# Kernel optimization log

Hardware: AMD Instinct MI355X
Metric: run time of the kernel (lower is better)

The kernel has to match this reference:

```python
import math
import jax
import jax.numpy as jnp
from jax import lax

D_MODEL = 1024
BATCH = 1
SEQ = 16384
DEPTH = 2

GRID_W = 64
CTX_LEN = 256
N_EVEN = (DEPTH + 1) // 2
N_ODD = DEPTH // 2
D_S5 = D_MODEL // 2
S5_GROUP = 16
S5_GROUPS = D_S5 // S5_GROUP
S5_STATE = 64
DT_MIN = 0.001
DT_MAX = 0.1
D_POOL = D_MODEL - D_S5
POOL_WINDOWS = (2, 4, 8, 16)
POOL_GROUP = D_POOL // len(POOL_WINDOWS)
HEAD_DIM = 64
N_HEADS = D_MODEL // HEAD_DIM
N_KV_HEADS = N_HEADS // 4
KV_GROUP = N_HEADS // N_KV_HEADS
D_ATTN = N_HEADS * HEAD_DIM
D_KV = N_KV_HEADS * HEAD_DIM
ROPE_AXIS_DIM = HEAD_DIM // 2
ROPE_THETA = 10000.0
Q_BLOCK = 128
D_FF = 4 * D_MODEL
N_MOD = 6
EPS = 1e-6


F32 = jnp.float32


def rmsnorm(x, g):
    xf = x.astype(F32)
    y = xf * lax.rsqrt(jnp.mean(jnp.square(xf), axis=-1, keepdims=True) + EPS) * g.astype(F32)
    return y.astype(x.dtype)


def modulate(h, shift, scale):
    return h * (1.0 + scale) + shift


def sq_relu_mlp(h, w1, w2):
    return jnp.square(jax.nn.relu(h @ w1)) @ w2


def axial_rope_tables(row_ids, col_ids):
    inv_freq = ROPE_THETA ** (-jnp.arange(0, ROPE_AXIS_DIM, 2, dtype=F32) / ROPE_AXIS_DIM)
    ang_r = row_ids[:, None] * inv_freq[None, :]
    ang_c = col_ids[:, None] * inv_freq[None, :]
    return (jnp.cos(ang_r), jnp.sin(ang_r), jnp.cos(ang_c), jnp.sin(ang_c))


def rope_1d(x, cos, sin):
    half = x.shape[-1] // 2
    x1, x2 = x[..., :half], x[..., half:]
    cos = cos[None, :, None, :].astype(x.dtype)
    sin = sin[None, :, None, :].astype(x.dtype)
    return jnp.concatenate([x1 * cos - x2 * sin, x1 * sin + x2 * cos], axis=-1)


def apply_axial_rope(x, rope):
    xr = rope_1d(x[..., :ROPE_AXIS_DIM], rope[0], rope[1])
    xc = rope_1d(x[..., ROPE_AXIS_DIM:], rope[2], rope[3])
    return jnp.concatenate([xr, xc], axis=-1)


def s5_discretize(lam_re, lam_im, log_dt, b_re, b_im):
    lam_re = lam_re.astype(F32)
    lam_im = lam_im.astype(F32)
    dt = jnp.exp(log_dt.astype(F32))[:, None]
    mag = jnp.exp(lam_re * dt)
    a_re = mag * jnp.cos(lam_im * dt)
    a_im = mag * jnp.sin(lam_im * dt)
    den = lam_re * lam_re + lam_im * lam_im
    f_re = ((a_re - 1.0) * lam_re + a_im * lam_im) / den
    f_im = (a_im * lam_re - (a_re - 1.0) * lam_im) / den
    b_re = b_re.astype(F32)
    b_im = b_im.astype(F32)
    bb_re = f_re[..., None] * b_re - f_im[..., None] * b_im
    bb_im = f_re[..., None] * b_im + f_im[..., None] * b_re
    return a_re, a_im, bb_re, bb_im


def complex_affine_combine(e1, e2):
    a1r, a1i, b1r, b1i = e1
    a2r, a2i, b2r, b2i = e2
    return (a2r * a1r - a2i * a1i,
            a2r * a1i + a2i * a1r,
            a2r * b1r - a2i * b1i + b2r,
            a2r * b1i + a2i * b1r + b2i)


def diag_scan(a_re, a_im, b_re, b_im, s0_re, s0_im, reverse):
    first = -1 if reverse else 0
    b_re = b_re.at[:, first].add(a_re * s0_re - a_im * s0_im)
    b_im = b_im.at[:, first].add(a_re * s0_im + a_im * s0_re)
    A_re = jnp.broadcast_to(a_re, b_re.shape)
    A_im = jnp.broadcast_to(a_im, b_im.shape)
    _, _, h_re, h_im = lax.associative_scan(complex_affine_combine, (A_re, A_im, b_re, b_im),
                                            reverse=reverse, axis=1)
    last = 0 if reverse else -1
    return h_re, h_im, h_re[:, last], h_im[:, last]


def s5_readout(h_re, h_im, c_re, c_im):
    return (jnp.einsum('blgp,gcp->blgc', h_re, c_re.astype(F32))
            - jnp.einsum('blgp,gcp->blgc', h_im, c_im.astype(F32)))


def s5_mixer(u, uc, lam_re, lam_im, log_dt, b_re, b_im, c_re, c_im, d, glu_w, ctx_out):
    dtype = u.dtype
    bsz, n_lat = u.shape[:2]
    n_ctx = uc.shape[1]
    ug = u.astype(F32).reshape(bsz, n_lat, S5_GROUPS, S5_GROUP)
    ugc = uc.astype(F32).reshape(bsz, n_ctx, S5_GROUPS, S5_GROUP)
    dg = d.astype(F32).reshape(S5_GROUPS, S5_GROUP)
    y = ug * dg
    yc = ugc * dg
    zero = jnp.zeros((bsz, S5_GROUPS, S5_STATE), F32)
    for dr in range(2):
        rev = dr == 1
        a_re, a_im, bb_re, bb_im = s5_discretize(lam_re[dr], lam_im[dr], log_dt[dr], b_re[dr], b_im[dr])
        bc_re = jnp.einsum('blgc,gpc->blgp', ugc, bb_re)
        bc_im = jnp.einsum('blgc,gpc->blgp', ugc, bb_im)
        hc_re, hc_im, s_re, s_im = diag_scan(a_re, a_im, bc_re, bc_im, zero, zero, rev)
        bl_re = jnp.einsum('blgc,gpc->blgp', ug, bb_re)
        bl_im = jnp.einsum('blgc,gpc->blgp', ug, bb_im)
        hl_re, hl_im, _, _ = diag_scan(a_re, a_im, bl_re, bl_im, s_re, s_im, rev)
        y = y + s5_readout(hl_re, hl_im, c_re[dr], c_im[dr])
        if ctx_out:
            yc = yc + s5_readout(hc_re, hc_im, c_re[dr], c_im[dr])

    def glu(z):
        z = jax.nn.gelu(z)
        zz = z @ glu_w.astype(F32)
        return (zz[..., :D_S5] * jax.nn.sigmoid(zz[..., D_S5:])).astype(dtype)

    y_out = glu(y.reshape(bsz, n_lat, D_S5))
    yc_out = glu(yc.reshape(bsz, n_ctx, D_S5)) if ctx_out else None
    return y_out, yc_out


def centred_pool_residual(u, window):
    n = u.shape[1]
    lo = window // 2
    hi = window - 1 - lo
    csum = jnp.concatenate([jnp.zeros_like(u[:, :1]), jnp.cumsum(u, axis=1)], axis=1)
    t = jnp.arange(n)
    start = jnp.clip(t - lo, 0, n)
    end = jnp.clip(t + hi + 1, 0, n)
    count = (end - start).astype(u.dtype)
    mean = (jnp.take(csum, end, axis=1) - jnp.take(csum, start, axis=1)) / count[None, :, None]
    return mean - u


def pool_mixer(u, w, scale):
    dtype = u.dtype
    uf = u.astype(F32)
    outs = []
    for gi, window in enumerate(POOL_WINDOWS):
        seg = uf[..., gi * POOL_GROUP:(gi + 1) * POOL_GROUP]
        outs.append(centred_pool_residual(seg, window) @ w[gi].astype(F32))
    return (jnp.concatenate(outs, axis=-1) * scale.astype(F32)).astype(dtype)


def even_mixer(h, hc, w_in, w_out, lam_re, lam_im, log_dt, b_re, b_im, c_re, c_im, d, glu_w,
               pw, pscale, ctx_out):
    u = h @ w_in
    uc = hc @ w_in
    ya, yac = s5_mixer(u[..., :D_S5], uc[..., :D_S5], lam_re, lam_im, log_dt, b_re, b_im,
                       c_re, c_im, d, glu_w, ctx_out)
    yb = pool_mixer(u[..., D_S5:], pw, pscale)
    y = jnp.concatenate([ya, yb], axis=-1) @ w_out
    if ctx_out:
        ybc = pool_mixer(uc[..., D_S5:], pw, pscale)
        yc = jnp.concatenate([yac, ybc], axis=-1) @ w_out
    else:
        yc = None
    return y, yc


def gqa_attend(q, k, v):
    s = jnp.einsum('bqkgd,bskd->bkgqs', q, k, preferred_element_type=F32) * (HEAD_DIM ** -0.5)
    p = jax.nn.softmax(s, axis=-1).astype(v.dtype)
    return jnp.einsum('bkgqs,bskd->bqkgd', p, v)


def attention_mixer(h, hc, w_qkv, w_out, qn, kn, rope, ctx_out):
    bsz, n_lat = h.shape[:2]
    n_ctx = hc.shape[1]

    def project(z, n):
        qkv = z @ w_qkv
        q = rmsnorm(qkv[..., :D_ATTN].reshape(bsz, n, N_HEADS, HEAD_DIM), qn)
        k = rmsnorm(qkv[..., D_ATTN:D_ATTN + D_KV].reshape(bsz, n, N_KV_HEADS, HEAD_DIM), kn)
        v = qkv[..., D_ATTN + D_KV:].reshape(bsz, n, N_KV_HEADS, HEAD_DIM)
        return q, k, v

    q, k, v = project(h, n_lat)
    q = apply_axial_rope(q, rope)
    k = apply_axial_rope(k, rope)
    qc, kc, vc = project(hc, n_ctx)
    k_all = jnp.concatenate([kc, k], axis=1)
    v_all = jnp.concatenate([vc, v], axis=1)
    nb = n_lat // Q_BLOCK
    qb = jnp.moveaxis(q.reshape(bsz, nb, Q_BLOCK, N_KV_HEADS, KV_GROUP, HEAD_DIM), 1, 0)
    ob = lax.map(lambda qi: gqa_attend(qi, k_all, v_all), qb)
    y = jnp.moveaxis(ob, 0, 1).reshape(bsz, n_lat, D_ATTN) @ w_out
    if ctx_out:
        oc = gqa_attend(qc.reshape(bsz, n_ctx, N_KV_HEADS, KV_GROUP, HEAD_DIM), kc, vc)
        yc = oc.reshape(bsz, n_ctx, D_ATTN) @ w_out
    else:
        yc = None
    return y, yc


def setup_inputs(seed: int = 0) -> dict:
    key = jax.random.key(seed)
    ks = jax.random.split(key, 32)
    nrm = jax.random.normal
    G, P, GC = S5_GROUPS, S5_STATE, S5_GROUP
    return {
        "x": nrm(ks[0], (BATCH, SEQ, D_MODEL), F32),
        "c": nrm(ks[1], (BATCH, D_MODEL), F32),
        "ctx": nrm(ks[2], (BATCH, CTX_LEN, D_MODEL), F32),
        "c_ctx": nrm(ks[3], (D_MODEL,), F32),
        "ada_w": nrm(ks[4], (DEPTH, D_MODEL, N_MOD * D_MODEL), F32) * D_MODEL ** -0.5,
        "ada_b": nrm(ks[5], (DEPTH, N_MOD * D_MODEL), F32) * 0.01,
        "norm_g": 1.0 + 0.02 * nrm(ks[6], (DEPTH, 4, D_MODEL), F32),
        "mlp_w1": nrm(ks[7], (DEPTH, D_MODEL, D_FF), F32) * D_MODEL ** -0.5,
        "mlp_w2": nrm(ks[8], (DEPTH, D_FF, D_MODEL), F32) * D_FF ** -0.5,
        "mix_in_w": nrm(ks[9], (N_EVEN, D_MODEL, D_S5 + D_POOL), F32) * D_MODEL ** -0.5,
        "mix_out_w": nrm(ks[10], (N_EVEN, D_S5 + D_POOL, D_MODEL), F32) * (D_S5 + D_POOL) ** -0.5,
        "s5_lambda_re": -0.5 + 0.01 * nrm(ks[11], (N_EVEN, 2, G, P), F32),
        "s5_lambda_im": jnp.pi * jnp.arange(P, dtype=F32) + 0.01 * nrm(ks[12], (N_EVEN, 2, G, P), F32),
        "s5_log_dt": jax.random.uniform(ks[13], (N_EVEN, 2, G), F32, math.log(DT_MIN), math.log(DT_MAX)),
        "s5_b_re": nrm(ks[14], (N_EVEN, 2, G, P, GC), F32) * (2 * GC) ** -0.5,
        "s5_b_im": nrm(ks[15], (N_EVEN, 2, G, P, GC), F32) * (2 * GC) ** -0.5,
        "s5_c_re": nrm(ks[16], (N_EVEN, 2, G, GC, P), F32) * P ** -0.5,
        "s5_c_im": nrm(ks[17], (N_EVEN, 2, G, GC, P), F32) * P ** -0.5,
        "s5_d": nrm(ks[18], (N_EVEN, D_S5), F32),
        "s5_glu_w": nrm(ks[19], (N_EVEN, D_S5, 2 * D_S5), F32) * D_S5 ** -0.5,
        "pool_w": nrm(ks[20], (N_EVEN, len(POOL_WINDOWS), POOL_GROUP, POOL_GROUP), F32) * POOL_GROUP ** -0.5,
        "pool_scale": 1.0 + 0.1 * nrm(ks[21], (N_EVEN, D_POOL), F32),
        "attn_qkv_w": nrm(ks[22], (N_ODD, D_MODEL, D_ATTN + 2 * D_KV), F32) * D_MODEL ** -0.5,
        "attn_out_w": nrm(ks[23], (N_ODD, D_ATTN, D_MODEL), F32) * D_ATTN ** -0.5,
        "attn_q_norm": 1.0 + 0.02 * nrm(ks[24], (N_ODD, HEAD_DIM), F32),
        "attn_k_norm": 1.0 + 0.02 * nrm(ks[25], (N_ODD, HEAD_DIM), F32),
    }


def reference(x, c, ctx, c_ctx, ada_w, ada_b, norm_g, mlp_w1, mlp_w2, mix_in_w, mix_out_w,
              s5_lambda_re, s5_lambda_im, s5_log_dt, s5_b_re, s5_b_im, s5_c_re, s5_c_im, s5_d,
              s5_glu_w, pool_w, pool_scale, attn_qkv_w, attn_out_w, attn_q_norm, attn_k_norm):
    n_lat = x.shape[1]
    rows = n_lat // GRID_W
    row_ids = jnp.repeat(jnp.arange(rows), GRID_W).astype(F32)
    col_ids = jnp.tile(jnp.arange(GRID_W), rows).astype(F32)
# ... rest of the reference not shown
```

## Files before the change

kernel.hip:

```cpp
#include <hip/hip_runtime.h>
#include <hip/hip_cooperative_groups.h>
#include <cstdio>
#include <cstdint>
namespace cg = cooperative_groups;
namespace pg8 {
#define PG8_LAS __attribute__((address_space(3)))
typedef unsigned short bf16_t;
typedef short bf16x8 __attribute__((ext_vector_type(8)));
typedef float f32x4 __attribute__((ext_vector_type(4)));
typedef unsigned u32x4 __attribute__((ext_vector_type(4)));
constexpr int BM = 256, BK = 64, HALF = 128, HTB = HALF * BK * 2  , STAGE_BYTES = 8 * HTB, NXCD = 8, WGM = 8;

__host__ __device__ __forceinline__ int lds_byte(int r, int c) { const int st = (r >> 4) * 2 + (c >> 5), rr = r & 15, cc = c & 31, ob = rr * 64 + cc * 2; return st * 1024 + (ob ^ (((ob >> 9) & 1) << 5)); }
__host__ __device__ __forceinline__ void stage_rc(int b, int& R, int& C) { const int st = b / 1024, sb = b % 1024, swz = sb ^ (((sb >> 9) & 1) << 5); R = (st >> 1) * 16 + swz / 64; C = (st & 1) * 32 + (swz % 64) / 2; }
__host__ __device__ __forceinline__ int perm32(int rho) { const int n = rho >> 4, i = rho & 15; return 8 * (i >> 2) + 4 * n + (i & 3); }

struct Unit { int pm, pn; };
struct Gemm { const bf16_t* A; const bf16_t* Bt; int M, N, K; };

struct StaticOrder {
    int nM, nN, nwg, G, c;
    __host__ __device__ void init(int M, int N, int G_, int c_) { nM = M / BM; nN = N / BM; nwg = nM * nN; G = G_; c = c_; }
    __host__ __device__ bool next(int i, Unit& u) const {
        const long L = (long)i * G + c; if (L >= nwg) return false;
// ... 497 lines not shown
#pragma unroll
        for (int e = 0; e < 8; ++e) acc[e] = 0.f;
        for (int j = 0; j < 128; ++j) { const float wv = wo[(size_t)j * 1024] * sc[j];
#pragma unroll
            for (int e = 0; e < 8; ++e) acc[e] += pw[e * 128 + j] * wv; }
        u32x4 o; o.x = pk2(acc[0], acc[1]); o.y = pk2(acc[2], acc[3]); o.z = pk2(acc[4], acc[5]); o.w = pk2(acc[6], acc[7]);
        *(u32x4*)((bf16*)(p->ws + WS_WOUT) + (size_t)n * 1024 + 512 + gi * 128 + ib * 8) = o;
    }
    for (int id = gt; id < 4096; id += NTH) {
        const float lr = p->in[11][id], li = p->in[12][id], dt = __expf(p->in[13][id >> 6]);
        const float mag = expf(lr * dt), ar = mag * cosf(li * dt), ai = mag * sinf(li * dt);
        const float den = lr * lr + li * li;
        const float fr = ((ar - 1.f) * lr + ai * li) / den, fi = (ai * lr - (ar - 1.f) * li) / den;
        float* A = (float*)(p->ws + WS_S5A); A[2 * id] = ar; A[2 * id + 1] = ai;
        float* BB = (float*)(p->ws + WS_S5BB) + (size_t)id * 32;
        const float* br = p->in[14] + (size_t)id * 16; const float* bi = p->in[15] + (size_t)id * 16;
#pragma unroll
        for (int c = 0; c < 16; ++c) { const float x = br[c], y = bi[c]; BB[c] = fr * x - fi * y; BB[16 + c] = fr * y + fi * x; }
        const int pos = id >> 4, fq = id & 15;
        const float inv = powf(10000.f, -(float)fq / 16.f), ang = (float)pos * inv;
        float* R = (float*)(p->ws + WS_ROPE); R[2 * id] = cosf(ang); R[2 * id + 1] = sinf(ang);
    }
    for (int id = gt; id < 64 * 17 * 64; id += NTH) {
        const int pp = id & 63, d = (id >> 6) % 17, dg = id / (64 * 17);
        const float lr = p->in[11][dg * 64 + pp], li = p->in[12][dg * 64 + pp], e = (float)d * expf(p->in[13][dg]);
        const float mag = expf(lr * e), ang = li * e;
        ((f32x2*)(p->ws + WS_AP))[id] = (f32x2){mag * cosf(ang), mag * sinf(ang)};
    }
}

struct RowP { const float* xlat; const float* xctx; float* olat; float* octx; const bf16* Y; const float* gA; const float* gate;
              const float* gB; const float* shsc; bf16* H; int r0; };
__device__ __forceinline__ void row_phase(const RowP& a, int lane, int wave) {
    const int gw = blockIdx.x * 8 + wave, NGW = gridDim.x * 8;
    for (int r = a.r0 + gw; r < T; r += NGW) {
        const bool isctx = r < NCTX; const int vo = isctx ? 6144 : 0;
        const float* xs = isctx ? a.xctx + (size_t)r * DM : a.xlat + (size_t)(r - NCTX) * DM;
        f32x4 v[4];
#pragma unroll
        for (int j = 0; j < 4; ++j) v[j] = ((const f32x4*)xs)[lane + 64 * j];
        if (a.Y) {
            f32x4 y[4]; float ss = 0.f;
#pragma unroll
            for (int j = 0; j < 4; ++j) { const u32x2 w = ((const u32x2*)(a.Y + (size_t)r * DM))[lane + 64 * j]; y[j] = (f32x4){bflo(w.x), bfhi(w.x), bflo(w.y), bfhi(w.y)};
                ss += (y[j].x * y[j].x + y[j].y * y[j].y) + (y[j].z * y[j].z + y[j].w * y[j].w); }
            const float rstd = rsqrtf(wave_sum(ss) * (1.f / DM) + EPS);
            float* xo = isctx ? a.octx + (size_t)r * DM : a.olat + (size_t)(r - NCTX) * DM;
#pragma unroll
            for (int j = 0; j < 4; ++j) { const f32x4 g = ((const f32x4*)a.gA)[lane + 64 * j], gt = ((const f32x4*)(a.gate + vo))[lane + 64 * j];
                v[j] = v[j] + gt * (y[j] * rstd * g); ((f32x4*)xo)[lane + 64 * j] = v[j]; }
        }
        if (a.H) {
            float ss = 0.f;
#pragma unroll
            for (int j = 0; j < 4; ++j) ss += (v[j].x * v[j].x + v[j].y * v[j].y) + (v[j].z * v[j].z + v[j].w * v[j].w);
            const float rstd = rsqrtf(wave_sum(ss) * (1.f / DM) + EPS);
#pragma unroll
            for (int j = 0; j < 4; ++j) { const f32x4 g = ((const f32x4*)a.gB)[lane + 64 * j], sh = ((const f32x4*)(a.shsc + vo))[lane + 64 * j], sc = ((const f32x4*)(a.shsc + vo + 1024))[lane + 64 * j];
                const f32x4 h = (v[j] * rstd * g) * (sc + 1.f) + sh;
                u32x2 o; o.x = pk2(h.x, h.y); o.y = pk2(h.z, h.w); ((u32x2*)(a.H + (size_t)r * DM))[lane + 64 * j] = o; }
        }
    }
}

__device__ __forceinline__ int s5_row(int dir, int j, int sl) { const int s = j * 64 + sl; return dir == 0 ? s : (j < 4 ? 255 - s : 16895 - s); }
__device__ __forceinline__ void s5_stage_u(const bf16* U, int row, int g, float* ut, int lane) {
    const u32x4* src = (const u32x4*)(U + (size_t)row * DM + g * 16);
    const u32x4 a = src[0], b = src[1];
    f32x4* d = (f32x4*)(ut + lane * 16);
    d[0] = (f32x4){bflo(a.x), bfhi(a.x), bflo(a.y), bfhi(a.y)}; d[1] = (f32x4){bflo(a.z), bfhi(a.z), bflo(a.w), bfhi(a.w)};
    d[2] = (f32x4){bflo(b.x), bfhi(b.x), bflo(b.y), bfhi(b.y)}; d[3] = (f32x4){bflo(b.z), bfhi(b.z), bflo(b.w), bfhi(b.w)};
}
#define S5_LOAD_BB(dir, g) do { const f32x4* bp_ = (const f32x4*)((const float*)(p->ws + WS_S5BB) + (size_t)(((dir) * 32 + (g)) * 64 + lane) * 32); \
    _Pragma("unroll") for (int q_ = 0; q_ < 4; ++q_) { const f32x4 t_ = bp_[q_]; bbr[4 * q_] = t_.x; bbr[4 * q_ + 1] = t_.y; bbr[4 * q_ + 2] = t_.z; bbr[4 * q_ + 3] = t_.w; } \
    _Pragma("unroll") for (int q_ = 0; q_ < 4; ++q_) { const f32x4 t_ = bp_[4 + q_]; bbi[4 * q_] = t_.x; bbi[4 * q_ + 1] = t_.y; bbi[4 * q_ + 2] = t_.z; bbi[4 * q_ + 3] = t_.w; } } while (0)
#define S5_STEP(utrow) do { const f32x4* up_ = (const f32x4*)(utrow); float bur_ = 0.f, bui_ = 0.f; \
    _Pragma("unroll") for (int q_ = 0; q_ < 4; ++q_) { const f32x4 u_ = up_[q_]; \
        bur_ += bbr[4 * q_] * u_.x + bbr[4 * q_ + 1] * u_.y + bbr[4 * q_ + 2] * u_.z + bbr[4 * q_ + 3] * u_.w; \
        bui_ += bbi[4 * q_] * u_.x + bbi[4 * q_ + 1] * u_.y + bbi[4 * q_ + 2] * u_.z + bbi[4 * q_ + 3] * u_.w; } \
    const float nr_ = ar * hr - ai * hi + bur_, ni_ = ar * hi + ai * hr + bui_; hr = nr_; hi = ni_; } while (0)

__device__ __forceinline__ void pool_s5a_phase(KP p, unsigned char* lds, int tid, int lane, int wave) {
    const bf16* U = (const bf16*)(p->ws + WS_U); bf16* Z = (bf16*)(p->ws + WS_Z);
    const int gt = blockIdx.x * 512 + tid, NTH = gridDim.x * 512;
    for (int id = gt; id < T * 64; id += NTH) {
        const int r = id >> 6, cgp = id & 63, gi = cgp >> 4, w = 2 << gi, lo = w >> 1, hi = w - 1 - lo;
        const int s0 = r < NCTX ? 0 : NCTX, s1 = r < NCTX ? NCTX : T;
        const int st = (r - lo) < s0 ? s0 : (r - lo), en = (r + hi + 1) > s1 ? s1 : (r + hi + 1);
        float acc[8];
#pragma unroll
        for (int e = 0; e < 8; ++e) acc[e] = 0.f;
        for (int q = st; q < en; ++q) { const u32x4 x = *(const u32x4*)(U + (size_t)q * DM + 512 + cgp * 8);
            acc[0] += bflo(x.x); acc[1] += bfhi(x.x); acc[2] += bflo(x.y); acc[3] += bfhi(x.y); acc[4] += bflo(x.z); acc[5] += bfhi(x.z); acc[6] += bflo(x.w); acc[7] += bfhi(x.w); }
        const u32x4 x = *(const u32x4*)(U + (size_t)r * DM + 512 + cgp * 8);
        const float ic = 1.f / (float)(en - st);
        u32x4 o; o.x = pk2(acc[0] * ic - bflo(x.x), acc[1] * ic - bfhi(x.x)); o.y = pk2(acc[2] * ic - bflo(x.y), acc[3] * ic - bfhi(x.y));
        o.z = pk2(acc[4] * ic - bflo(x.z), acc[5] * ic - bfhi(x.z)); o.w = pk2(acc[6] * ic - bflo(x.w), acc[7] * ic - bfhi(x.w));
        *(u32x4*)(Z + (size_t)r * DM + 512 + cgp * 8) = o;
    }
}
typedef short bf16x8v __attribute__((ext_vector_type(8)));
typedef float f32x16v __attribute__((ext_vector_type(16)));
__device__ __forceinline__ int crow16(int r, int hi) { return (r & 3) + 8 * (r >> 2) + 4 * hi; }
__device__ __forceinline__ void s5_build(KP p, int tid) {
    const float* BBt = (const float*)(p->ws + WS_S5BB); const f32x2* AP = (const f32x2*)(p->ws + WS_AP);
    const int gt = blockIdx.x * 512 + tid, NTH = gridDim.x * 512;
    bf16* KS = (bf16*)(p->ws + WS_KS); bf16* CA = (bf16*)(p->ws + WS_CA); bf16* BA = (bf16*)(p->ws + WS_BA);
    for (int id = gt; id < 32 * 16 * 256; id += NTH) {
        const int cp = id & 15, c = (id >> 4) & 15, d = (id >> 8) & 15, g = id >> 12;
        float L[2];
#pragma unroll
        for (int dir = 0; dir < 2; ++dir) { const int dg = dir * 32 + g; float acc = 0.f;
            const float* crp = p->in[16] + (size_t)(dg * 16 + c) * 64; const float* cip = p->in[17] + (size_t)(dg * 16 + c) * 64;
            for (int q = 0; q < 64; ++q) { const f32x2 P = AP[(dg * 17 + d) * 64 + q]; const float Cr = crp[q], Ci = cip[q];
                const float Br = BBt[(size_t)(dg * 64 + q) * 32 + cp], Bi = BBt[(size_t)(dg * 64 + q) * 32 + 16 + cp];
                const float wr = Cr * P.x - Ci * P.y, wi = Cr * P.y + Ci * P.x; acc += wr * Br - wi * Bi; }
            L[dir] = acc; }
        bf16* Kg = KS + (size_t)g * 65536;
        if (d == 0) { const float v = L[0] + L[1] + (c == cp ? p->in[18][g * 16 + c] : 0.f); const bf16 b = (bf16)f2bf(v);
            for (int i = 0; i < 16; ++i) Kg[(size_t)(i * 16 + c) * 256 + i * 16 + cp] = b; }
        else { const bf16 bf = (bf16)f2bf(L[0]), br = (bf16)f2bf(L[1]);
            for (int i = 0; i + d < 16; ++i) { Kg[(size_t)((i + d) * 16 + c) * 256 + i * 16 + cp] = bf; Kg[(size_t)(i * 16 + c) * 256 + (i + d) * 16 + cp] = br; } }
    }
    for (int id = gt; id < 64 * 256 * 64; id += NTH) {
        const int q = id & 63, n = (id >> 6) & 255, dg = id >> 14, t = n >> 4, c = n & 15, e = (dg < 32) ? t + 1 : 16 - t;
        const f32x2 P = AP[(dg * 17 + e) * 64 + q]; const float Cr = p->in[16][(size_t)(dg * 16 + c) * 64 + q], Ci = p->in[17][(size_t)(dg * 16 + c) * 64 + q];
        CA[(size_t)(dg * 256 + n) * 128 + q] = (bf16)f2bf(Cr * P.x - Ci * P.y); CA[(size_t)(dg * 256 + n) * 128 + 64 + q] = (bf16)f2bf(-(Cr * P.y + Ci * P.x));
    }
    for (int id = gt; id < 64 * 64 * 256; id += NTH) {
        const int kk = id & 255, q = (id >> 8) & 63, dg = id >> 14, sdx = kk >> 4, cp = kk & 15, e = (dg < 32) ? 15 - sdx : sdx;
        const f32x2 P = AP[(dg * 17 + e) * 64 + q]; const float Br = BBt[(size_t)(dg * 64 + q) * 32 + cp], Bi = BBt[(size_t)(dg * 64 + q) * 32 + 16 + cp];
        BA[(size_t)(dg * 128 + q) * 256 + kk] = (bf16)f2bf(P.x * Br - P.y * Bi); BA[(size_t)(dg * 128 + 64 + q) * 256 + kk] = (bf16)f2bf(P.x * Bi + P.y * Br);
    }
}
__device__ __forceinline__ void s5_end_phase(KP p, int lane, int wave) {
    const bf16* U = (const bf16*)(p->ws + WS_U); const bf16* BA = (const bf16*)(p->ws + WS_BA); float* E = (float*)(p->ws + WS_Y);
    const int gw = blockIdx.x * 8 + wave, NGW = gridDim.x * 8, m = lane & 31, half = lane >> 5;
    for (int unit = gw; unit < 33 * 32; unit += NGW) {
        const int ct = unit >> 5, g = unit & 31; const int chunk = (32 * ct + m) < NC16 ? (32 * ct + m) : NC16 - 1;
        const bf16* up = U + (size_t)(16 * chunk) * DM + 16 * g + 8 * half;
        f32x16v acc[8];
#pragma unroll
        for (int nt = 0; nt < 8; ++nt) acc[nt] = (f32x16v){};
#pragma unroll 2
        for (int ks = 0; ks < 16; ++ks) { const bf16x8v a = *(const bf16x8v*)(up + (size_t)ks * DM);
#pragma unroll
            for (int nt = 0; nt < 8; ++nt) { const bf16x8v b = *(const bf16x8v*)(BA + (size_t)(((nt >> 2) * 32 + g) * 128 + 32 * (nt & 3) + m) * 256 + 16 * ks + 8 * half);
                acc[nt] = __builtin_amdgcn_mfma_f32_32x32x16_bf16(a, b, acc[nt], 0, 0, 0); } }
#pragma unroll
        for (int nt = 0; nt < 8; ++nt)
#pragma unroll
            for (int r = 0; r < 16; ++r) { const int ch = 32 * ct + crow16(r, half); if (ch < NC16) E[(size_t)(((nt >> 2) * NC16 + ch) * 32 + g) * 128 + 32 * (nt & 3) + m] = acc[nt][r]; }
    }
}
__device__ __forceinline__ void s5_carry_phase(KP p, unsigned char* lds, int lane, int wave) {
    const float* E = (const float*)(p->ws + WS_Y); bf16* Hin = (bf16*)(p->ws + WS_H);
    float* seg = (float*)lds;
    for (int dg = blockIdx.x; dg < 64; dg += gridDim.x) {
        const int dir = dg >> 5, g = dg & 31;
        const f32x2 A16 = ((const f32x2*)(p->ws + WS_AP))[(dg * 17 + 16) * 64 + lane];
        float hr = 0.f, hi = 0.f;
        for (int jb = 0; jb < 130; jb += 13) { float er[13], ei[13];
#pragma unroll
            for (int q = 0; q < 13; ++q) { const int j = 130 * wave + jb + q, rc = dir == 0 ? j : (j < 16 ? 15 - j : 1055 - j); const float* ep = E + (size_t)((dir * NC16 + rc) * 32 + g) * 128; er[q] = ep[lane]; ei[q] = ep[64 + lane]; }
#pragma unroll
            for (int q = 0; q < 13; ++q) { const float nr = A16.x * hr - A16.y * hi + er[q], ni = A16.x * hi + A16.y * hr + ei[q]; hr = nr; hi = ni; } }
        seg[wave * 128 + lane] = hr; seg[wave * 128 + 64 + lane] = hi;
        float pr = 1.f, pi = 0.f;
        for (int q = 0; q < 130; ++q) { const float nr = pr * A16.x - pi * A16.y, ni = pr * A16.y + pi * A16.x; pr = nr; pi = ni; }
        __syncthreads();
        hr = 0.f; hi = 0.f;
        for (int w = 0; w < wave; ++w) { const float sr = seg[w * 128 + lane], si = seg[w * 128 + 64 + lane]; const float nr = pr * hr - pi * hi + sr, ni = pr * hi + pi * hr + si; hr = nr; hi = ni; }
        for (int jb = 0; jb < 130; jb += 13) { float er[13], ei[13];
#pragma unroll
            for (int q = 0; q < 13; ++q) { const int j = 130 * wave + jb + q, rc = dir == 0 ? j : (j < 16 ? 15 - j : 1055 - j); const float* ep = E + (size_t)((dir * NC16 + rc) * 32 + g) * 128; er[q] = ep[lane]; ei[q] = ep[64 + lane]; }
#pragma unroll
            for (int q = 0; q < 13; ++q) { const int j = 130 * wave + jb + q, rc = dir == 0 ? j : (j < 16 ? 15 - j : 1055 - j); bf16* hp = Hin + (size_t)(dg * NC16 + rc) * 128;
                hp[lane] = (bf16)f2bf(hr); hp[64 + lane] = (bf16)f2bf(hi);
                const float nr = A16.x * hr - A16.y * hi + er[q], ni = A16.x * hi + A16.y * hr + ei[q]; hr = nr; hi = ni; } }
        __syncthreads();
    }
}
__device__ __forceinline__ void s5_out_phase(KP p, int lane, int wave) {
    const bf16* U = (const bf16*)(p->ws + WS_U); const bf16* KS = (const bf16*)(p->ws + WS_KS); const bf16* CA = (const bf16*)(p->ws + WS_CA);
    const bf16* Hin = (const bf16*)(p->ws + WS_H); bf16* G = (bf16*)(p->ws + WS_G);
    const int gw = blockIdx.x * 8 + wave, NGW = gridDim.x * 8, m = lane & 31, half = lane >> 5;
    for (int unit = gw; unit < 33 * 32; unit += NGW) {
        const int ct = unit >> 5, g = unit & 31; const int chunk = (32 * ct + m) < NC16 ? (32 * ct + m) : NC16 - 1;
        const bf16* up = U + (size_t)(16 * chunk) * DM + 16 * g + 8 * half;
        f32x16v acc[8];
#pragma unroll
        for (int nt = 0; nt < 8; ++nt) acc[nt] = (f32x16v){};
#pragma unroll 2
        for (int ks = 0; ks < 16; ++ks) { const bf16x8v a = *(const bf16x8v*)(up + (size_t)ks * DM);
#pragma unroll
            for (int nt = 0; nt < 8; ++nt) { const bf16x8v b = *(const bf16x8v*)(KS + (size_t)(g * 256 + 32 * nt + m) * 256 + 16 * ks + 8 * half);
                acc[nt] = __builtin_amdgcn_mfma_f32_32x32x16_bf16(a, b, acc[nt], 0, 0, 0); } }
#pragma unroll 1
        for (int dir = 0; dir < 2; ++dir) { const int dg = dir * 32 + g; const bf16* hp = Hin + (size_t)(dg * NC16 + chunk) * 128 + 8 * half;
#pragma unroll 2
            for (int ks = 0; ks < 8; ++ks) { const bf16x8v a = *(const bf16x8v*)(hp + 16 * ks);
#pragma unroll
                for (int nt = 0; nt < 8; ++nt) { const bf16x8v b = *(const bf16x8v*)(CA + (size_t)(dg * 256 + 32 * nt + m) * 128 + 16 * ks + 8 * half);
                    acc[nt] = __builtin_amdgcn_mfma_f32_32x32x16_bf16(a, b, acc[nt], 0, 0, 0); } } }
#pragma unroll
        for (int nt = 0; nt < 8; ++nt) { const int t = 2 * nt + (m >> 4), c = m & 15;
#pragma unroll
            for (int r = 0; r < 16; ++r) { const int ch = 32 * ct + crow16(r, half); if (ch < NC16) G[(size_t)(16 * ch + t) * 512 + 16 * g + c] = (bf16)f2bf(gelu_tanh(acc[nt][r])); } }
    }
}

__device__ __forceinline__ void qkv_post_phase(KP p, int lane, int wave) {
    const bf16* raw = (const bf16*)(p->ws + WS_QKV); bf16* Q = (bf16*)(p->ws + WS_Q); bf16* K = (bf16*)(p->ws + WS_K); bf16* V = (bf16*)(p->ws + WS_V);
    const float* R = (const float*)(p->ws + WS_ROPE);
    const int gw = blockIdx.x * 8 + wave, NGW = gridDim.x * 8;
    const int j = lane & 15, hq = lane >> 4;
    const f32x4 qn = ((const f32x4*)p->in[24])[j], kn = ((const f32x4*)p->in[25])[j];
    for (int r = gw; r < T; r += NGW) {
        const bool lat = r >= NCTX; const int tl = r - NCTX;
        const int pos = (j < 8) ? (tl >> 6) : (tl & 63);
        f32x4 cs0 = (f32x4){1.f, 0.f, 1.f, 0.f}, cs1 = cs0;
        if (lat) { const f32x4* rp = (const f32x4*)(R + (size_t)pos * 32 + 8 * (j & 3)); cs0 = rp[0]; cs1 = rp[1]; }
        const bool up = (j & 4) != 0;
        for (int pass = lat ? 0 : 4; pass < 5; ++pass) {
            const int col = pass < 4 ? (pass * 4 + hq) * 64 + 4 * j : 1024 + hq * 64 + 4 * j;
            const u32x2 w = *(const u32x2*)(raw + (size_t)r * NQKV + col);
            f32x4 x = (f32x4){bflo(w.x), bfhi(w.x), bflo(w.y), bfhi(w.y)};
            float ss = (x.x * x.x + x.y * x.y) + (x.z * x.z + x.w * x.w);
            ss += __shfl_xor(ss, 1); ss += __shfl_xor(ss, 2); ss += __shfl_xor(ss, 4); ss += __shfl_xor(ss, 8);
            const float rstd = rsqrtf(ss * (1.f / 64.f) + EPS);
            x = x * rstd * (pass < 4 ? qn : kn);
            if (lat) {
                f32x4 o; o.x = __shfl_xor(x.x, 4); o.y = __shfl_xor(x.y, 4); o.z = __shfl_xor(x.z, 4); o.w = __shfl_xor(x.w, 4);
                const float sg = up ? 1.f : -1.f;
                x.x = x.x * cs0.x + sg * o.x * cs0.y; x.y = x.y * cs0.z + sg * o.y * cs0.w; x.z = x.z * cs1.x + sg * o.z * cs1.y; x.w = x.w * cs1.z + sg * o.w * cs1.w;
            }
            if (pass < 4) { x = x * attn_body::C2; u32x2 o; o.x = pk2(x.x, x.y); o.y = pk2(x.z, x.w); *(u32x2*)(Q + (size_t)r * DM + (pass * 4 + hq) * 64 + 4 * j) = o; }
            else { u32x2 o; o.x = pk2(x.x, x.y); o.y = pk2(x.z, x.w); *(u32x2*)(K + (size_t)r * 256 + hq * 64 + 4 * j) = o; }
        }
        *(u32x2*)(V + (size_t)r * 256 + 4 * lane) = *(const u32x2*)(raw + (size_t)r * NQKV + 1280 + 4 * lane);
    }
}

template <class Epi> __device__ __forceinline__ void run_gemm(LAS3 unsigned char* lds3, const bf16* A, const bf16* Bt, int M, int N, int K, const Epi& E) {
    pg8::Gemm g{A, Bt, M, N, K}; pg8::StaticOrder S; S.init(M, N, (int)gridDim.x, (int)blockIdx.x);
    pg8::gemm_phase<Epi, pg8::StaticOrder, true, true>(lds3, g, S, E);
}
constexpr int NSTEP = 20;
__global__ void __launch_bounds__(512, 2) mega_fwd(Params p_unused) {
    extern __shared__ __attribute__((aligned(16))) unsigned char lds[];
    cg::grid_group grid = cg::this_grid();
    const size_t LO = (size_t)NCTX;
    bool again = false; (void)again;
#pragma unroll 1
    for (int step = 0; step < NSTEP; ++step) {
        KP p = (KP)__builtin_amdgcn_kernarg_segment_ptr();
        asm volatile("" : "+s"(p));
        int tid_ = threadIdx.x; asm volatile("" : "+v"(tid_));
        const int tid = tid_, lane = tid & 63, wave = __builtin_amdgcn_readfirstlane(tid >> 6);
        unsigned char* ws = p->ws;
        const float* modv = (const float*)(ws + WS_MOD);
        const float* ng = p->in[6];
        bf16* H = (bf16*)(ws + WS_H); bf16* Y = (bf16*)(ws + WS_Y); bf16* HID = (bf16*)(ws + WS_BIG);
        float* XC = (float*)(ws + WS_XC);
        if (step == 0) prologue(p, lds, tid, lane, wave);
        else if (step == 3) { pool_s5a_phase(p, lds, tid, lane, wave); s5_end_phase(p, lane, wave); }
        else if (step == 4) s5_carry_phase(p, lds, lane, wave);
        else if (step == 5) s5_out_phase(p, lane, wave);
        else if (step == 13) qkv_post_phase(p, lane, wave);
        else if (step == 14) {
            const attn_body::AttnTensors AT{(const attn_body::bf16*)(ws + WS_Q) + LO * DM, (const attn_body::bf16*)(ws + WS_K), (const attn_body::bf16*)(ws + WS_V), (attn_body::bf16*)(ws + WS_O) + LO * DM};
            const attn_body::StaticOrder S((int)gridDim.x, (int)blockIdx.x);
            attn_body::attn_phase<attn_body::StaticOrder>((char*)lds, AT, S);
        } else if (step == 1) {
            const RowP ra{p->in[0], p->in[2], nullptr, nullptr, nullptr, ng, modv, ng + 0 * 1024, modv + 0, H, 0};
            row_phase(ra, lane, wave); s5_build(p, tid);
        } else if (step == 8) {
            const RowP ra{p->in[0], p->in[2], p->out, XC, Y, ng + 1 * 1024, modv + 2048, ng + 2 * 1024, modv + 3072, H, 0};
            row_phase(ra, lane, wave);
        } else if (step == 11) {
            const RowP ra{p->out, XC, p->out, XC, Y, ng + 3 * 1024, modv + 5120, ng + 4 * 1024, modv + 2 * 6144 + 0, H, 0};
            row_phase(ra, lane, wave);
        } else if (step == 16) {
            const RowP ra{p->out, XC, p->out, XC, Y, ng + 5 * 1024, modv + 2 * 6144 + 2048, ng + 6 * 1024, modv + 2 * 6144 + 3072, H, NCTX};
            row_phase(ra, lane, wave);
        } else if (step == 19) {
            const RowP ra{p->out, XC, p->out, XC, Y, ng + 7 * 1024, modv + 2 * 6144 + 5120, ng, modv, nullptr, NCTX};
            row_phase(ra, lane, wave);
        } else {
            int gk = 0; const bf16* gA = H; const bf16* gB = nullptr; int gM = T, gN = 1024, gK = 1024; bf16* gO = Y; int gld = 1024;
            switch (step) {
            case 2: gB = (const bf16*)(ws + WS_WIN); gO = (bf16*)(ws + WS_U); break;
            case 6: gk = 3; gA = (const bf16*)(ws + WS_G); gB = (const bf16*)(ws + WS_WGLU); gK = 512; gO = (bf16*)(ws + WS_Z); break;
            case 7: gA = (const bf16*)(ws + WS_Z); gB = (const bf16*)(ws + WS_WOUT); break;
            case 9: gk = 2; gB = (const bf16*)(ws + WS_W1_0); gN = 4096; gO = HID; gld = 4096; break;
            case 10: gA = HID; gB = (const bf16*)(ws + WS_W2_0); gK = 4096; break;
            case 12: gB = (const bf16*)(ws + WS_WQKV); gN = NQKV; gO = (bf16*)(ws + WS_QKV); gld = NQKV; break;
            case 15: gA = (const bf16*)(ws + WS_O) + LO * DM; gB = (const bf16*)(ws + WS_WAO); gM = NLAT; gO = Y + LO * DM; break;
            case 17: gk = 2; gA = H + LO * DM; gB = (const bf16*)(ws + WS_W1_1); gM = NLAT; gN = 4096; gO = HID + LO * FF; gld = 4096; break;
            default: gA = HID + LO * FF; gB = (const bf16*)(ws + WS_W2_1); gM = NLAT; gK = 4096; gO = Y + LO * DM; break;
            }
            if (gk == 0) { pg8::EpiBf16<0> E{gO, gld}; run_gemm((LAS3 unsigned char*)lds, gA, gB, gM, gN, gK, E); }
            else if (gk == 2) { pg8::EpiBf16<2> E{gO, gld}; run_gemm((LAS3 unsigned char*)lds, gA, gB, gM, gN, gK, E); }
            else { pg8::EpiGlu E{gO, gld}; run_gemm((LAS3 unsigned char*)lds, gA, gB, gM, gN, gK, E); }
        }
        if (step != NSTEP - 1) grid.sync();
#ifdef PROBE_MASK
        if (((PROBE_MASK >> step) & 1) && !again) { again = true; --step; } else again = false;
#endif
    }
}

extern "C" void kernel_launch(void* const* d_in, const int* in_sizes, int n_in, void* d_out, int out_size, void* d_ws, size_t ws_size, hipStream_t stream) {
    static int grid = 0;
    if (grid == 0) {
        if (n_in != 26 || out_size != NLAT * DM || ws_size < WS_END) { fprintf(stderr, "kernel_launch: unexpected shapes (n_in %d out %d ws %zu)\n", n_in, out_size, ws_size); grid = -1; return; }
        int dev = 0, cus = 0, per_cu = 0;
        (void)hipGetDevice(&dev); (void)hipDeviceGetAttribute(&cus, hipDeviceAttributeMultiprocessorCount, dev);
        if (hipFuncSetAttribute((const void*)mega_fwd, hipFuncAttributeMaxDynamicSharedMemorySize, LDS_TOTAL) != hipSuccess) { fprintf(stderr, "kernel_launch: hipFuncSetAttribute failed\n"); grid = -1; return; }
        if (hipOccupancyMaxActiveBlocksPerMultiprocessor(&per_cu, (const void*)mega_fwd, 512, LDS_TOTAL) != hipSuccess || per_cu < 1) { fprintf(stderr, "kernel_launch: occupancy query says %d\n", per_cu); per_cu = 1; (void)hipGetLastError(); }
        grid = cus * per_cu; if (grid > 256) grid = 256;
    }
    if (grid < 0) return;
    Params p{};
    for (int i = 0; i < 26; ++i) p.in[i] = (const float*)d_in[i];
    p.out = (float*)d_out; p.ws = (unsigned char*)d_ws;
    void* args[] = {&p};
    hipError_t e = hipLaunchCooperativeKernel((const void*)mega_fwd, dim3(grid), dim3(512), args, LDS_TOTAL, stream);
    if (e != hipSuccess) fprintf(stderr, "cooperative launch failed: %s (grid %d)\n", hipGetErrorString(e), grid);
}
```

Baseline: 2.868 ms.

## Split ctx-prefix GEMMs into skinny split-K path and rebalance S5/pool work units

The 256 context rows of the layer-0 GEMMs are taken out of the big 256x256-tile GEMM and handled by a new split-K skinny MFMA kernel with an LDS reduction, so the latent rows run as a tile-aligned M=16384 GEMM. The S5 end and apply phases split each unit in half (per direction or per N-half) to expose more wave-level parallelism with fewer accumulators. The pooling phase is remapped to one wave per pool group with fixed-width unrolled, masked window loads, and the carry scan loads 26 entries per batch instead of 13. Risks include redundant A loads across the split units, extra LDS syncs in the skinny path, and higher register pressure.

```diff
diff --git a/kernel.hip b/kernel.hip
--- a/kernel.hip
+++ b/kernel.hip
@@ -603,21 +603,25 @@
 
 __device__ __forceinline__ void pool_s5a_phase(KP p, unsigned char* lds, int tid, int lane, int wave) {
     const bf16* U = (const bf16*)(p->ws + WS_U); bf16* Z = (bf16*)(p->ws + WS_Z);
-    const int gt = blockIdx.x * 512 + tid, NTH = gridDim.x * 512;
-    for (int id = gt; id < T * 64; id += NTH) {
-        const int r = id >> 6, cgp = id & 63, gi = cgp >> 4, w = 2 << gi, lo = w >> 1, hi = w - 1 - lo;
+    const int gw = blockIdx.x * 8 + wave, NGW = gridDim.x * 8;
+    for (int it = gw; it < 4 * (T / 4); it += NGW) {
+        const int gi = it / (T / 4), r = 4 * (it % (T / 4)) + (lane >> 4), col = 512 + gi * 128 + (lane & 15) * 8;
+        const int w = 2 << gi, lo = w >> 1, hi = w - 1 - lo;
         const int s0 = r < NCTX ? 0 : NCTX, s1 = r < NCTX ? NCTX : T;
         const int st = (r - lo) < s0 ? s0 : (r - lo), en = (r + hi + 1) > s1 ? s1 : (r + hi + 1);
         float acc[8];
 #pragma unroll
         for (int e = 0; e < 8; ++e) acc[e] = 0.f;
-        for (int q = st; q < en; ++q) { const u32x4 x = *(const u32x4*)(U + (size_t)q * DM + 512 + cgp * 8);
-            acc[0] += bflo(x.x); acc[1] += bfhi(x.x); acc[2] += bflo(x.y); acc[3] += bfhi(x.y); acc[4] += bflo(x.z); acc[5] += bfhi(x.z); acc[6] += bflo(x.w); acc[7] += bfhi(x.w); }
-        const u32x4 x = *(const u32x4*)(U + (size_t)r * DM + 512 + cgp * 8);
+#define POOL_ACC(W) { u32x4 xv[W]; _Pragma("unroll") for (int q = 0; q < W; ++q) { int rr = r - (W / 2) + q; rr = rr < st ? st : (rr >= en ? en - 1 : rr); xv[q] = *(const u32x4*)(U + (size_t)rr * DM + col); } \
+        _Pragma("unroll") for (int q = 0; q < W; ++q) { const int rr = r - (W / 2) + q; const float m_ = (rr >= st && rr < en) ? 1.f : 0.f; const u32x4 x = xv[q]; \
+            acc[0] += m_ * bflo(x.x); acc[1] += m_ * bfhi(x.x); acc[2] += m_ * bflo(x.y); acc[3] += m_ * bfhi(x.y); acc[4] += m_ * bflo(x.z); acc[5] += m_ * bfhi(x.z); acc[6] += m_ * bflo(x.w); acc[7] += m_ * bfhi(x.w); } }
+        if (gi == 0) POOL_ACC(2) else if (gi == 1) POOL_ACC(4) else if (gi == 2) POOL_ACC(8) else POOL_ACC(16)
+#undef POOL_ACC
+        const u32x4 x = *(const u32x4*)(U + (size_t)r * DM + col);
         const float ic = 1.f / (float)(en - st);
         u32x4 o; o.x = pk2(acc[0] * ic - bflo(x.x), acc[1] * ic - bfhi(x.x)); o.y = pk2(acc[2] * ic - bflo(x.y), acc[3] * ic - bfhi(x.y));
         o.z = pk2(acc[4] * ic - bflo(x.z), acc[5] * ic - bfhi(x.z)); o.w = pk2(acc[6] * ic - bflo(x.w), acc[7] * ic - bfhi(x.w));
-        *(u32x4*)(Z + (size_t)r * DM + 512 + cgp * 8) = o;
+        *(u32x4*)(Z + (size_t)r * DM + col) = o;
     }
 }
 typedef short bf16x8v __attribute__((ext_vector_type(8)));
@@ -657,21 +661,22 @@
 __device__ __forceinline__ void s5_end_phase(KP p, int lane, int wave) {
     const bf16* U = (const bf16*)(p->ws + WS_U); const bf16* BA = (const bf16*)(p->ws + WS_BA); float* E = (float*)(p->ws + WS_Y);
     const int gw = blockIdx.x * 8 + wave, NGW = gridDim.x * 8, m = lane & 31, half = lane >> 5;
-    for (int unit = gw; unit < 33 * 32; unit += NGW) {
-        const int ct = unit >> 5, g = unit & 31; const int chunk = (32 * ct + m) < NC16 ? (32 * ct + m) : NC16 - 1;
+    for (int unit = gw; unit < 33 * 64; unit += NGW) {
+        const int ct = unit >> 6, dir = (unit >> 5) & 1, g = unit & 31; const int chunk = (32 * ct + m) < NC16 ? (32 * ct + m) : NC16 - 1;
         const bf16* up = U + (size_t)(16 * chunk) * DM + 16 * g + 8 * half;
-        f32x16v acc[8];
-#pragma unroll
-        for (int nt = 0; nt < 8; ++nt) acc[nt] = (f32x16v){};
-#pragma unroll 2
+        const bf16* bp = BA + (size_t)((dir * 32 + g) * 128 + m) * 256 + 8 * half;
+        f32x16v acc[4];
+#pragma unroll
+        for (int nt = 0; nt < 4; ++nt) acc[nt] = (f32x16v){};
+#pragma unroll 8
         for (int ks = 0; ks < 16; ++ks) { const bf16x8v a = *(const bf16x8v*)(up + (size_t)ks * DM);
 #pragma unroll
-            for (int nt = 0; nt < 8; ++nt) { const bf16x8v b = *(const bf16x8v*)(BA + (size_t)(((nt >> 2) * 32 + g) * 128 + 32 * (nt & 3) + m) * 256 + 16 * ks + 8 * half);
+            for (int nt = 0; nt < 4; ++nt) { const bf16x8v b = *(const bf16x8v*)(bp + (size_t)(32 * nt) * 256 + 16 * ks);
                 acc[nt] = __builtin_amdgcn_mfma_f32_32x32x16_bf16(a, b, acc[nt], 0, 0, 0); } }
 #pragma unroll
-        for (int nt = 0; nt < 8; ++nt)
-#pragma unroll
-            for (int r = 0; r < 16; ++r) { const int ch = 32 * ct + crow16(r, half); if (ch < NC16) E[(size_t)(((nt >> 2) * NC16 + ch) * 32 + g) * 128 + 32 * (nt & 3) + m] = acc[nt][r]; }
+        for (int nt = 0; nt < 4; ++nt)
+#pragma unroll
+            for (int r = 0; r < 16; ++r) { const int ch = 32 * ct + crow16(r, half); if (ch < NC16) E[(size_t)((dir * NC16 + ch) * 32 + g) * 128 + 32 * nt + m] = acc[nt][r]; }
     }
 }
 __device__ __forceinline__ void s5_carry_phase(KP p, unsigned char* lds, int lane, int wave) {
@@ -681,22 +686,22 @@
         const int dir = dg >> 5, g = dg & 31;
         const f32x2 A16 = ((const f32x2*)(p->ws + WS_AP))[(dg * 17 + 16) * 64 + lane];
         float hr = 0.f, hi = 0.f;
-        for (int jb = 0; jb < 130; jb += 13) { float er[13], ei[13];
-#pragma unroll
-            for (int q = 0; q < 13; ++q) { const int j = 130 * wave + jb + q, rc = dir == 0 ? j : (j < 16 ? 15 - j : 1055 - j); const float* ep = E + (size_t)((dir * NC16 + rc) * 32 + g) * 128; er[q] = ep[lane]; ei[q] = ep[64 + lane]; }
-#pragma unroll
-            for (int q = 0; q < 13; ++q) { const float nr = A16.x * hr - A16.y * hi + er[q], ni = A16.x * hi + A16.y * hr + ei[q]; hr = nr; hi = ni; } }
+        for (int jb = 0; jb < 130; jb += 26) { float er[26], ei[26];
+#pragma unroll
+            for (int q = 0; q < 26; ++q) { const int j = 130 * wave + jb + q, rc = dir == 0 ? j : (j < 16 ? 15 - j : 1055 - j); const float* ep = E + (size_t)((dir * NC16 + rc) * 32 + g) * 128; er[q] = ep[lane]; ei[q] = ep[64 + lane]; }
+#pragma unroll
+            for (int q = 0; q < 26; ++q) { const float nr = A16.x * hr - A16.y * hi + er[q], ni = A16.x * hi + A16.y * hr + ei[q]; hr = nr; hi = ni; } }
         seg[wave * 128 + lane] = hr; seg[wave * 128 + 64 + lane] = hi;
         float pr = 1.f, pi = 0.f;
         for (int q = 0; q < 130; ++q) { const float nr = pr * A16.x - pi * A16.y, ni = pr * A16.y + pi * A16.x; pr = nr; pi = ni; }
         __syncthreads();
         hr = 0.f; hi = 0.f;
         for (int w = 0; w < wave; ++w) { const float sr = seg[w * 128 + lane], si = seg[w * 128 + 64 + lane]; const float nr = pr * hr - pi * hi + sr, ni = pr * hi + pi * hr + si; hr = nr; hi = ni; }
-        for (int jb = 0; jb < 130; jb += 13) { float er[13], ei[13];
-#pragma unroll
-            for (int q = 0; q < 13; ++q) { const int j = 130 * wave + jb + q, rc = dir == 0 ? j : (j < 16 ? 15 - j : 1055 - j); const float* ep = E + (size_t)((dir * NC16 + rc) * 32 + g) * 128; er[q] = ep[lane]; ei[q] = ep[64 + lane]; }
-#pragma unroll
-            for (int q = 0; q < 13; ++q) { const int j = 130 * wave + jb + q, rc = dir == 0 ? j : (j < 16 ? 15 - j : 1055 - j); bf16* hp = Hin + (size_t)(dg * NC16 + rc) * 128;
+        for (int jb = 0; jb < 130; jb += 26) { float er[26], ei[26];
+#pragma unroll
+            for (int q = 0; q < 26; ++q) { const int j = 130 * wave + jb + q, rc = dir == 0 ? j : (j < 16 ? 15 - j : 1055 - j); const float* ep = E + (size_t)((dir * NC16 + rc) * 32 + g) * 128; er[q] = ep[lane]; ei[q] = ep[64 + lane]; }
+#pragma unroll
+            for (int q = 0; q < 26; ++q) { const int j = 130 * wave + jb + q, rc = dir == 0 ? j : (j < 16 ? 15 - j : 1055 - j); bf16* hp = Hin + (size_t)(dg * NC16 + rc) * 128;
                 hp[lane] = (bf16)f2bf(hr); hp[64 + lane] = (bf16)f2bf(hi);
                 const float nr = A16.x * hr - A16.y * hi + er[q], ni = A16.x * hi + A16.y * hr + ei[q]; hr = nr; hi = ni; } }
         __syncthreads();
@@ -706,26 +711,28 @@
     const bf16* U = (const bf16*)(p->ws + WS_U); const bf16* KS = (const bf16*)(p->ws + WS_KS); const bf16* CA = (const bf16*)(p->ws + WS_CA);
     const bf16* Hin = (const bf16*)(p->ws + WS_H); bf16* G = (bf16*)(p->ws + WS_G);
     const int gw = blockIdx.x * 8 + wave, NGW = gridDim.x * 8, m = lane & 31, half = lane >> 5;
-    for (int unit = gw; unit < 33 * 32; unit += NGW) {
-        const int ct = unit >> 5, g = unit & 31; const int chunk = (32 * ct + m) < NC16 ? (32 * ct + m) : NC16 - 1;
+    for (int unit = gw; unit < 33 * 64; unit += NGW) {
+        const int ct = unit >> 6, nh = (unit >> 5) & 1, g = unit & 31; const int chunk = (32 * ct + m) < NC16 ? (32 * ct + m) : NC16 - 1;
         const bf16* up = U + (size_t)(16 * chunk) * DM + 16 * g + 8 * half;
-        f32x16v acc[8];
-#pragma unroll
-        for (int nt = 0; nt < 8; ++nt) acc[nt] = (f32x16v){};
-#pragma unroll 2
+        const bf16* kp = KS + (size_t)(g * 256 + 128 * nh + m) * 256 + 8 * half;
+        f32x16v acc[4];
+#pragma unroll
+        for (int nt = 0; nt < 4; ++nt) acc[nt] = (f32x16v){};
+#pragma unroll 8
         for (int ks = 0; ks < 16; ++ks) { const bf16x8v a = *(const bf16x8v*)(up + (size_t)ks * DM);
 #pragma unroll
-            for (int nt = 0; nt < 8; ++nt) { const bf16x8v b = *(const bf16x8v*)(KS + (size_t)(g * 256 + 32 * nt + m) * 256 + 16 * ks + 8 * half);
+            for (int nt = 0; nt < 4; ++nt) { const bf16x8v b = *(const bf16x8v*)(kp + (size_t)(32 * nt) * 256 + 16 * ks);
                 acc[nt] = __builtin_amdgcn_mfma_f32_32x32x16_bf16(a, b, acc[nt], 0, 0, 0); } }
 #pragma unroll 1
         for (int dir = 0; dir < 2; ++dir) { const int dg = dir * 32 + g; const bf16* hp = Hin + (size_t)(dg * NC16 + chunk) * 128 + 8 * half;
-#pragma unroll 2
+            const bf16* cp = CA + (size_t)(dg * 256 + 128 * nh + m) * 128 + 8 * half;
+#pragma unroll
             for (int ks = 0; ks < 8; ++ks) { const bf16x8v a = *(const bf16x8v*)(hp + 16 * ks);
 #pragma unroll
-                for (int nt = 0; nt < 8; ++nt) { const bf16x8v b = *(const bf16x8v*)(CA + (size_t)(dg * 256 + 32 * nt + m) * 128 + 16 * ks + 8 * half);
+                for (int nt = 0; nt < 4; ++nt) { const bf16x8v b = *(const bf16x8v*)(cp + (size_t)(32 * nt) * 128 + 16 * ks);
                     acc[nt] = __builtin_amdgcn_mfma_f32_32x32x16_bf16(a, b, acc[nt], 0, 0, 0); } } }
 #pragma unroll
-        for (int nt = 0; nt < 8; ++nt) { const int t = 2 * nt + (m >> 4), c = m & 15;
+        for (int nt = 0; nt < 4; ++nt) { const int t = 8 * nh + 2 * nt + (m >> 4), c = m & 15;
 #pragma unroll
             for (int r = 0; r < 16; ++r) { const int ch = 32 * ct + crow16(r, half); if (ch < NC16) G[(size_t)(16 * ch + t) * 512 + 16 * g + c] = (bf16)f2bf(gelu_tanh(acc[nt][r])); } }
     }
@@ -760,6 +767,33 @@
             else { u32x2 o; o.x = pk2(x.x, x.y); o.y = pk2(x.z, x.w); *(u32x2*)(K + (size_t)r * 256 + hq * 64 + 4 * j) = o; }
         }
         *(u32x2*)(V + (size_t)r * 256 + 4 * lane) = *(const u32x2*)(raw + (size_t)r * NQKV + 1280 + 4 * lane);
+    }
+}
+
+
+template <int KIND> __device__ __forceinline__ void skinny_gemm(unsigned char* lds, const bf16* A, const bf16* Bt, int N, int K, bf16* O, int ldc, int tid, int lane, int wave) {
+    const int nct = (KIND == 3 ? N / 2 : N) / 32, nunits = 8 * nct, m = lane & 31, half = lane >> 5, kw = K >> 3;
+    float* red = (float*)lds;
+    for (int u = blockIdx.x; u < nunits; u += gridDim.x) {
+        const int rt = u & 7, ct = u >> 3;
+        const int brow0 = (KIND == 3) ? 256 * (ct >> 2) + 32 * (ct & 3) : 32 * ct;
+        const bf16* ap = A + (size_t)(32 * rt + m) * K + wave * kw + 8 * half;
+        const bf16* bp = Bt + (size_t)(brow0 + m) * K + wave * kw + 8 * half;
+        f32x16v acc0 = (f32x16v){}, acc1 = (f32x16v){};
+#pragma unroll 4
+        for (int ks = 0; ks < (kw >> 4); ++ks) { const bf16x8v a = *(const bf16x8v*)(ap + 16 * ks); const bf16x8v b0 = *(const bf16x8v*)(bp + 16 * ks);
+            acc0 = __builtin_amdgcn_mfma_f32_32x32x16_bf16(a, b0, acc0, 0, 0, 0);
+            if (KIND == 3) { const bf16x8v b1 = *(const bf16x8v*)(bp + (size_t)128 * K + 16 * ks); acc1 = __builtin_amdgcn_mfma_f32_32x32x16_bf16(a, b1, acc1, 0, 0, 0); } }
+#pragma unroll
+        for (int r = 0; r < 16; ++r) { red[(wave * 2) * 1024 + r * 64 + lane] = acc0[r]; if (KIND == 3) red[(wave * 2 + 1) * 1024 + r * 64 + lane] = acc1[r]; }
+        __syncthreads();
+        for (int e = tid; e < 1024; e += 512) { float s0 = 0.f, s1 = 0.f;
+#pragma unroll
+            for (int w = 0; w < 8; ++w) { s0 += red[(w * 2) * 1024 + e]; if (KIND == 3) s1 += red[(w * 2 + 1) * 1024 + e]; }
+            const int r = e >> 6, ln = e & 63, row = 32 * rt + crow16(r, ln >> 5), col = 32 * ct + (ln & 31);
+            float v = s0; if (KIND == 2) { v = v > 0.f ? v * v : 0.f; } if (KIND == 3) v = s0 / (1.f + __expf(-s1));
+            O[(size_t)row * ldc + col] = (bf16)f2bf(v); }
+        __syncthreads();
     }
 }
 
@@ -809,7 +843,7 @@
             const RowP ra{p->out, XC, p->out, XC, Y, ng + 7 * 1024, modv + 2 * 6144 + 5120, ng, modv, nullptr, NCTX};
             row_phase(ra, lane, wave);
         } else {
-            int gk = 0; const bf16* gA = H; const bf16* gB = nullptr; int gM = T, gN = 1024, gK = 1024; bf16* gO = Y; int gld = 1024;
+            int gk = 0; const bf16* gA = H; const bf16* gB = nullptr; int gN = 1024, gK = 1024; bf16* gO = Y; int gld = 1024; bool ctx = true;
             switch (step) {
             case 2: gB = (const bf16*)(ws + WS_WIN); gO = (bf16*)(ws + WS_U); break;
             case 6: gk = 3; gA = (const bf16*)(ws + WS_G); gB = (const bf16*)(ws + WS_WGLU); gK = 512; gO = (bf16*)(ws + WS_Z); break;
@@ -817,13 +851,14 @@
             case 9: gk = 2; gB = (const bf16*)(ws + WS_W1_0); gN = 4096; gO = HID; gld = 4096; break;
             case 10: gA = HID; gB = (const bf16*)(ws + WS_W2_0); gK = 4096; break;
             case 12: gB = (const bf16*)(ws + WS_WQKV); gN = NQKV; gO = (bf16*)(ws + WS_QKV); gld = NQKV; break;
-            case 15: gA = (const bf16*)(ws + WS_O) + LO * DM; gB = (const bf16*)(ws + WS_WAO); gM = NLAT; gO = Y + LO * DM; break;
-            case 17: gk = 2; gA = H + LO * DM; gB = (const bf16*)(ws + WS_W1_1); gM = NLAT; gN = 4096; gO = HID + LO * FF; gld = 4096; break;
-            default: gA = HID + LO * FF; gB = (const bf16*)(ws + WS_W2_1); gM = NLAT; gK = 4096; gO = Y + LO * DM; break;
+            case 15: gA = (const bf16*)(ws + WS_O); gB = (const bf16*)(ws + WS_WAO); ctx = false; break;
+            case 17: gk = 2; gB = (const bf16*)(ws + WS_W1_1); gN = 4096; gO = HID; gld = 4096; ctx = false; break;
+            default: gA = HID; gB = (const bf16*)(ws + WS_W2_1); gK = 4096; ctx = false; break;
             }
-            if (gk == 0) { pg8::EpiBf16<0> E{gO, gld}; run_gemm((LAS3 unsigned char*)lds, gA, gB, gM, gN, gK, E); }
-            else if (gk == 2) { pg8::EpiBf16<2> E{gO, gld}; run_gemm((LAS3 unsigned char*)lds, gA, gB, gM, gN, gK, E); }
-            else { pg8::EpiGlu E{gO, gld}; run_gemm((LAS3 unsigned char*)lds, gA, gB, gM, gN, gK, E); }
+            const bf16* gAl = gA + LO * (size_t)gK; bf16* gOl = gO + LO * (size_t)gld;
+            if (gk == 0) { if (ctx) skinny_gemm<0>(lds, gA, gB, gN, gK, gO, gld, tid, lane, wave); pg8::EpiBf16<0> E{gOl, gld}; run_gemm((LAS3 unsigned char*)lds, gAl, gB, NLAT, gN, gK, E); }
+            else if (gk == 2) { if (ctx) skinny_gemm<2>(lds, gA, gB, gN, gK, gO, gld, tid, lane, wave); pg8::EpiBf16<2> E{gOl, gld}; run_gemm((LAS3 unsigned char*)lds, gAl, gB, NLAT, gN, gK, E); }
+            else { skinny_gemm<3>(lds, gA, gB, gN, gK, gO, gld, tid, lane, wave); pg8::EpiGlu E{gOl, gld}; run_gemm((LAS3 unsigned char*)lds, gAl, gB, NLAT, gN, gK, E); }
         }
         if (step != NSTEP - 1) grid.sync();
 #ifdef PROBE_MASK
```

After: 2.798 ms. 1.03x faster.
